# Optimization experiments

Measured on AMD Instinct MI355X. Metric: run time of the kernel, lower is better.

## Reference

```python
"""Two layers of a hybrid chunk-causal streaming encoder, one inference step for two request groups.

Layer: x += 0.5*SwiGLU1(RMSNorm(x)); x += W_out[concat(diffattn | multiscale pool | short gated conv)](RMSNorm(x)) with one combined
input projection W_in; x += 0.5*SwiGLU2(RMSNorm(x)). Final RMSNorm.

Inputs:
  x_prompt (BATCH, SEQ, D_MODEL), positions 0..SEQ-1, no history
  x_sample (DEC_BATCH, DEC_SEQ, D_MODEL), positions PAST_LEN..PAST_LEN+DEC_SEQ-1
  cache_k, cache_v (DEPTH, DEC_BATCH, PAST_LEN, A_HEADS, 2*A_HEAD_DIM): rotated keys [k1|k2] and values
  state_pool (DEPTH, DEC_BATCH, POOL_HIST, B_WIDTH): last 15 pooling-mixer input rows
  state_conv (DEPTH, DEC_BATCH, CONV_W-1, C_WIDTH): last 2 gated conv input rows
Returns (y_prompt, y_sample, k_prompt, v_prompt, pool_prompt, conv_prompt, k_sample, v_sample, pool_sample, conv_sample):
  y_prompt (BATCH, SEQ, D_MODEL); y_sample (DEC_BATCH, DEC_SEQ, D_MODEL)
  k_prompt, v_prompt (DEPTH, BATCH, SEQ, A_HEADS, 2*A_HEAD_DIM)
  pool_prompt (DEPTH, BATCH, POOL_HIST, B_WIDTH); conv_prompt (DEPTH, BATCH, CONV_W-1, C_WIDTH)
  k_sample, v_sample (DEPTH, DEC_BATCH, DEC_SEQ, A_HEADS, 2*A_HEAD_DIM)
  pool_sample (DEPTH, DEC_BATCH, POOL_HIST, B_WIDTH); conv_sample (DEPTH, DEC_BATCH, CONV_W-1, C_WIDTH)
"""
import math
import jax, jax.numpy as jnp
from jax import lax


D_MODEL = 1024
BATCH = 8
SEQ = 2048
DEPTH = 2
DEC_BATCH = 8
DEC_SEQ = 32
PAST_LEN = 4096

CHUNK = 64
QBLK = 128
D_MIX = D_MODEL
A_WIDTH = D_MIX // 2
A_HEAD_DIM = 64
A_HEADS = A_WIDTH // (2 * A_HEAD_DIM)
A_VDIM = 2 * A_HEAD_DIM
ATTN_SCALE = A_HEAD_DIM ** -0.5
B_WIDTH = D_MIX // 4
POOL_WINDOWS = (2, 4, 8, 16)
N_POOL_GROUPS = len(POOL_WINDOWS)
POOL_GROUP = B_WIDTH // N_POOL_GROUPS
POOL_HIST = max(POOL_WINDOWS) - 1
C_WIDTH = D_MIX // 4
CONV_W = 3
D_FF = 2816
ROPE_THETA = 10000.0
EPS = 1e-6
NEG_INF = -1e30
D_IN = 3 * A_WIDTH + B_WIDTH + 3 * C_WIDTH
SPLITS = [A_WIDTH, 2 * A_WIDTH, 3 * A_WIDTH, 3 * A_WIDTH + B_WIDTH,
          3 * A_WIDTH + B_WIDTH + C_WIDTH, 3 * A_WIDTH + B_WIDTH + 2 * C_WIDTH]


F32 = jnp.float32


def rmsnorm(x, g):
    xf = x.astype(F32)
    y = xf * lax.rsqrt(jnp.mean(xf * xf, axis=-1, keepdims=True) + EPS)
    return (y * g.astype(F32)).astype(x.dtype)


def swiglu(x, wg, wu, wd):
    return (jax.nn.silu(x @ wg) * (x @ wu)) @ wd


def rope(x, pos):
    half = A_HEAD_DIM // 2
    inv = jnp.power(ROPE_THETA, -jnp.arange(half, dtype=F32) / half)
    ang = pos.astype(F32)[:, None] * inv[None, :]
    cos = jnp.cos(ang)[None, :, None, None, :]
    sin = jnp.sin(ang)[None, :, None, None, :]
    xf = x.astype(F32)
    x1, x2 = xf[..., :half], xf[..., half:]
    return jnp.concatenate([x1 * cos - x2 * sin, x2 * cos + x1 * sin], axis=-1).astype(x.dtype)


def diff_attend(q, k, v, mask, lam):
    s = jnp.einsum('bqhcd,bkhcd->bhcqk', q.astype(F32), k) * ATTN_SCALE
    if mask is not None:
        s = jnp.where(mask, s, NEG_INF)
    p = jax.nn.softmax(s, axis=-1)
    a = p[:, :, 0] - lam * p[:, :, 1]
    return jnp.einsum('bhqk,bkhe->bqhe', a, v)


def pool_mix(u_ext, pos, w_pool, scale):
    bsz, tot, _ = u_ext.shape
    t = tot - POOL_HIST
    uf = u_ext.astype(F32)
    cs = jnp.concatenate([jnp.zeros((bsz, 1, B_WIDTH), F32), jnp.cumsum(uf, axis=1)], axis=1)
    cur = uf[:, POOL_HIST:]
    outs = []
    for gi, w in enumerate(POOL_WINDOWS):
        lo, hi = gi * POOL_GROUP, (gi + 1) * POOL_GROUP
        wsum = cs[:, POOL_HIST + 1:, lo:hi] - cs[:, POOL_HIST + 1 - w:POOL_HIST + 1 - w + t, lo:hi]
        cnt = jnp.minimum(pos + 1, w).astype(F32)[None, :, None]
        outs.append(wsum / cnt - cur[..., lo:hi])
    d = jnp.stack(outs, axis=2)
    y = jnp.einsum('btgc,gce->btge', d, w_pool.astype(F32)).reshape(bsz, t, B_WIDTH)
    return (y * scale.astype(F32)).astype(u_ext.dtype)


def short_conv(v_ext, w):
    t = v_ext.shape[1] - (CONV_W - 1)
    y = w[0] * v_ext[:, 0:t]
    for j in range(1, CONV_W):
        y = y + w[j] * v_ext[:, j:j + t]
    return y


def run_trunk(x, pos, cache_k, cache_v, state_pool, state_conv, p):
    bsz, t, _ = x.shape
    new_k, new_v, new_pool, new_conv = [], [], [], []
    for l in range(DEPTH):
        h = rmsnorm(x, p['norm_ffn1'][l])
        x = x + 0.5 * swiglu(h, p['ffn1_gate'][l], p['ffn1_up'][l], p['ffn1_down'][l])
        h = rmsnorm(x, p['norm_mix'][l])
        z = h @ p['w_in'][l]
        q, k, v, u, hc, bg, cg = jnp.split(z, SPLITS, axis=-1)
        q = rope(q.reshape(bsz, t, A_HEADS, 2, A_HEAD_DIM), pos)
        k = rope(k.reshape(bsz, t, A_HEADS, 2, A_HEAD_DIM), pos)
        v = v.reshape(bsz, t, A_HEADS, A_VDIM)
        lam_init = 0.8 - 0.6 * math.exp(-0.3 * l)
        lq1, lk1 = p['lambda_q1'][l].astype(F32), p['lambda_k1'][l].astype(F32)
        lq2, lk2 = p['lambda_q2'][l].astype(F32), p['lambda_k2'][l].astype(F32)
        lam = jnp.exp(jnp.sum(lq1 * lk1)) - jnp.exp(jnp.sum(lq2 * lk2)) + lam_init
        cv = cg * hc
        if cache_k is None:
            kf, vf = k.astype(F32), v.astype(F32)
            nblk = t // QBLK
            qb = q.reshape(bsz, nblk, QBLK, A_HEADS, 2, A_HEAD_DIM).swapaxes(0, 1)
            key_chunk = jnp.arange(t) // CHUNK

            def blk(args):
                qi, bi = args
                q_chunk = (bi * QBLK + jnp.arange(QBLK)) // CHUNK
                mask = key_chunk[None, :] <= q_chunk[:, None]
                return diff_attend(qi, kf, vf, mask, lam)

            o = lax.map(blk, (qb, jnp.arange(nblk)))
            o = o.swapaxes(0, 1).reshape(bsz, t, A_HEADS, A_VDIM)
            pool_ext = jnp.concatenate([jnp.zeros((bsz, POOL_HIST, B_WIDTH), u.dtype), u], axis=1)
            conv_ext = jnp.concatenate([jnp.zeros((bsz, CONV_W - 1, C_WIDTH), cv.dtype), cv], axis=1)
        else:
            past = cache_k.shape[2]
            ck = cache_k[l].reshape(bsz, past, A_HEADS, 2, A_HEAD_DIM)
            k_all = jnp.concatenate([ck.astype(F32), k.astype(F32)], axis=1)
            v_all = jnp.concatenate([cache_v[l].astype(F32), v.astype(F32)], axis=1)
            o = diff_attend(q, k_all, v_all, None, lam)
            pool_ext = jnp.concatenate([state_pool[l].astype(u.dtype), u], axis=1)
            conv_ext = jnp.concatenate([state_conv[l].astype(cv.dtype), cv], axis=1)
        o = rmsnorm(o, p['subln'][l]) * (1.0 - lam_init)
        y_attn = o.reshape(bsz, t, A_WIDTH).astype(x.dtype)
        y_pool = pool_mix(pool_ext, pos, p['pool_w'][l], p['pool_scale'][l])
        y_conv = bg * short_conv(conv_ext, p['conv_w'][l])
        mix = jnp.concatenate([y_attn, y_pool, y_conv], axis=-1) @ p['w_out'][l]
        x = x + mix
        h = rmsnorm(x, p['norm_ffn2'][l])
        x = x + 0.5 * swiglu(h, p['ffn2_gate'][l], p['ffn2_up'][l], p['ffn2_down'][l])
        new_k.append(k.reshape(bsz, t, A_HEADS, 2 * A_HEAD_DIM))
        new_v.append(v)
        new_pool.append(pool_ext[:, -POOL_HIST:])
        new_conv.append(conv_ext[:, -(CONV_W - 1):])
    x = rmsnorm(x, p['final_norm'])
    return x, jnp.stack(new_k), jnp.stack(new_v), jnp.stack(new_pool), jnp.stack(new_conv)


def setup_inputs(seed: int = 0) -> dict:
    key = jax.random.key(seed)
    ks = jax.random.split(key, 32)

    def nrm(k, shape, s):
        return jax.random.normal(k, shape, F32) * s

    def gain(k, shape):
        return 1.0 + 0.1 * jax.random.normal(k, shape, F32)

    return {
        'x_prompt': nrm(ks[0], (BATCH, SEQ, D_MODEL), 1.0),
        'x_sample': nrm(ks[1], (DEC_BATCH, DEC_SEQ, D_MODEL), 1.0),
        'cache_k': nrm(ks[2], (DEPTH, DEC_BATCH, PAST_LEN, A_HEADS, 2 * A_HEAD_DIM), 1.0),
        'cache_v': nrm(ks[3], (DEPTH, DEC_BATCH, PAST_LEN, A_HEADS, A_VDIM), 1.0),
        'state_pool': nrm(ks[4], (DEPTH, DEC_BATCH, POOL_HIST, B_WIDTH), 1.0),
        'state_conv': nrm(ks[5], (DEPTH, DEC_BATCH, CONV_W - 1, C_WIDTH), 1.0),
        'norm_ffn1': gain(ks[6], (DEPTH, D_MODEL)),
        'ffn1_gate': nrm(ks[7], (DEPTH, D_MODEL, D_FF), D_MODEL ** -0.5),
        'ffn1_up': nrm(ks[8], (DEPTH, D_MODEL, D_FF), D_MODEL ** -0.5),
        'ffn1_down': nrm(ks[9], (DEPTH, D_FF, D_MODEL), D_FF ** -0.5),
        'norm_mix': gain(ks[10], (DEPTH, D_MODEL)),
        'w_in': nrm(ks[11], (DEPTH, D_MODEL, D_IN), D_MODEL ** -0.5),
        'lambda_q1': nrm(ks[12], (DEPTH, A_HEAD_DIM), 0.1),
        'lambda_k1': nrm(ks[13], (DEPTH, A_HEAD_DIM), 0.1),
        'lambda_q2': nrm(ks[14], (DEPTH, A_HEAD_DIM), 0.1),
        'lambda_k2': nrm(ks[15], (DEPTH, A_HEAD_DIM), 0.1),
        'subln': gain(ks[16], (DEPTH, A_VDIM)),
        'pool_w': nrm(ks[17], (DEPTH, N_POOL_GROUPS, POOL_GROUP, POOL_GROUP), POOL_GROUP ** -0.5),
        'pool_scale': gain(ks[18], (DEPTH, B_WIDTH)),
        'conv_w': nrm(ks[19], (DEPTH, CONV_W, C_WIDTH), CONV_W ** -0.5),
        'w_out': nrm(ks[20], (DEPTH, D_MIX, D_MODEL), D_MIX ** -0.5),
        'norm_ffn2': gain(ks[21], (DEPTH, D_MODEL)),
        'ffn2_gate': nrm(ks[22], (DEPTH, D_MODEL, D_FF), D_MODEL ** -0.5),
        'ffn2_up': nrm(ks[23], (DEPTH, D_MODEL, D_FF), D_MODEL ** -0.5),
        'ffn2_down': nrm(ks[24], (DEPTH, D_FF, D_MODEL), D_FF ** -0.5),
        'final_norm': gain(ks[25], (D_MODEL,)),
    }


def reference(x_prompt, x_sample, cache_k, cache_v, state_pool, state_conv,
              norm_ffn1, ffn1_gate, ffn1_up, ffn1_down, norm_mix, w_in,
              lambda_q1, lambda_k1, lambda_q2, lambda_k2, subln, pool_w, pool_scale, conv_w,
              w_out, norm_ffn2, ffn2_gate, ffn2_up, ffn2_down, final_norm):
    p = {
        'norm_ffn1': norm_ffn1, 'ffn1_gate': ffn1_gate, 'ffn1_up': ffn1_up, 'ffn1_down': ffn1_down,
        'norm_mix': norm_mix, 'w_in': w_in,
        'lambda_q1': lambda_q1, 'lambda_k1': lambda_k1, 'lambda_q2': lambda_q2, 'lambda_k2': lambda_k2,
        'subln': subln, 'pool_w': pool_w, 'pool_scale': pool_scale, 'conv_w': conv_w, 'w_out': w_out,
        'norm_ffn2': norm_ffn2, 'ffn2_gate': ffn2_gate, 'ffn2_up': ffn2_up, 'ffn2_down': ffn2_down,
        'final_norm': final_norm,
    }
    pos_prompt = jnp.arange(x_prompt.shape[1], dtype=jnp.int32)
    pos_sample = PAST_LEN + jnp.arange(x_sample.shape[1], dtype=jnp.int32)
    y_prompt, k_prompt, v_prompt, pool_prompt, conv_prompt = run_trunk(
        x_prompt, pos_prompt, None, None, None, None, p)
    y_sample, k_sample, v_sample, pool_sample, conv_sample = run_trunk(
        x_sample, pos_sample, cache_k, cache_v, state_pool, state_conv, p)
    return (y_prompt, y_sample, k_prompt, v_prompt, pool_prompt, conv_prompt,
            k_sample, v_sample, pool_sample, conv_sample)
```

## Files before the change

### kernel.hip

```cpp
#include <hip/hip_runtime.h>
#include <hip/hip_cooperative_groups.h>
#include <cstdio>
#include <cstdint>
namespace pg8 {
#define PG8_LAS __attribute__((address_space(3)))
typedef unsigned short bf16_t;
typedef short bf16x8 __attribute__((ext_vector_type(8)));
typedef float f32x4 __attribute__((ext_vector_type(4)));
typedef unsigned u32x4 __attribute__((ext_vector_type(4)));
constexpr int BM = 256, BK = 64, HALF = 128, HTB = HALF * BK * 2  , STAGE_BYTES = 8 * HTB, NXCD = 8, WGM = 8;

__host__ __device__ __forceinline__ int lds_byte(int r, int c) { const int st = (r >> 4) * 2 + (c >> 5), rr = r & 15, cc = c & 31, ob = rr * 64 + cc * 2; return st * 1024 + (ob ^ (((ob >> 9) & 1) << 5)); }
__host__ __device__ __forceinline__ void stage_rc(int b, int& R, int& C) { const int st = b / 1024, sb = b % 1024, swz = sb ^ (((sb >> 9) & 1) << 5); R = (st >> 1) * 16 + swz / 64; C = (st & 1) * 32 + (swz % 64) / 2; }
__host__ __device__ __forceinline__ int perm32(int rho) { const int n = rho >> 4, i = rho & 15; return 8 * (i >> 2) + 4 * n + (i & 3); }

struct Unit { int pm, pn; };
struct Gemm { const bf16_t* A; const bf16_t* Bt; int M, N, K; };

struct StaticOrder {
    int nM, nN, nwg, G, c;
    __host__ __device__ __forceinline__ void init(int M, int N, int G_, int c_) { nM = M / BM; nN = N / BM; nwg = nM * nN; G = G_; c = c_; }
    __host__ __device__ __forceinline__ bool next(int i, Unit& u) const {
        const long L = (long)i * G + c; if (L >= nwg) return false;
        int wgid = (int)L; { const int q = nwg / NXCD, r = nwg % NXCD, xcd = wgid % NXCD, off = wgid / NXCD; wgid = (xcd < r ? xcd * (q + 1) : r * (q + 1) + (xcd - r) * q) + off; }
// ... 62 lines not shown
        const int col0 = u.pn * BM + wc * 32 + 4 * fq;
        if (BASE16) {
            u32x2 braw[2][4][2][2];
#pragma unroll
            for (int ai = 0; ai < 2; ++ai)
#pragma unroll
                for (int m = 0; m < 4; ++m) { const size_t ro = (size_t)(u.pm * BM + ai * HALF + wr * 64 + m * 16 + fr) * 1024;
#pragma unroll
                    for (int bj = 0; bj < 2; ++bj)
#pragma unroll
                        for (int n = 0; n < 2; ++n) braw[ai][m][bj][n] = *(const u32x2*)((const bf16_t*)baseP + ro + col0 + bj * HALF + n * 16); }
#pragma unroll
            for (int ai = 0; ai < 2; ++ai)
#pragma unroll
                for (int m = 0; m < 4; ++m)
#pragma unroll
                    for (int bj = 0; bj < 2; ++bj)
#pragma unroll
                        for (int n = 0; n < 2; ++n) { const u32x2 bw = braw[ai][m][bj][n]; f32x4 bv; bv[0] = __builtin_bit_cast(float, bw.x << 16); bv[1] = __builtin_bit_cast(float, bw.x & 0xffff0000u); bv[2] = __builtin_bit_cast(float, bw.y << 16); bv[3] = __builtin_bit_cast(float, bw.y & 0xffff0000u);
                            acc[ai][bj][m][n] = bv + acc[ai][bj][m][n] * scale; }
        }
#pragma unroll
        for (int ai = 0; ai < 2; ++ai)
#pragma unroll
            for (int m = 0; m < 4; ++m) {
                const int rl = ai * HALF + wr * 64 + m * 16 + fr; const size_t ro = (size_t)(u.pm * BM + rl) * 1024;
                float ss = 0.f;
#pragma unroll
                for (int bj = 0; bj < 2; ++bj)
#pragma unroll
                    for (int n = 0; n < 2; ++n) { const int c = col0 + bj * HALF + n * 16; f32x4 v;
                        if (BASE16) v = acc[ai][bj][m][n];
                        else { v = *(const f32x4*)((const float*)baseP + ro + c) + acc[ai][bj][m][n] * scale; acc[ai][bj][m][n] = v; }
                        if (out) { u32x2 w; w.x = cvt_pk_bf16(v[0], v[1]); w.y = cvt_pk_bf16(v[2], v[3]); *(u32x2*)(out + ro + c) = w; }
                        ss += (v[0] * v[0] + v[1] * v[1]) + (v[2] * v[2] + v[3] * v[3]); }
                ss += __builtin_bit_cast(float, __builtin_amdgcn_ds_swizzle(__builtin_bit_cast(int, ss), (16 << 10) | 0x1f));
                { float a = ss, b2 = ss; asm volatile("s_nop 1\n\tv_permlane32_swap_b32 %0, %1\n\ts_nop 1" : "+v"(a), "+v"(b2)); ss = a + b2; }
                if (fq == 0) P[rl * 4 + wc] = ss;
                if (!BASE16 && (m & 1)) asm volatile("" ::: "memory");
            }
        asm volatile("s_waitcnt lgkmcnt(0)\n\ts_barrier" ::: "memory");
        const int t = wid * 64 + lane;
        if (t < 256) { const float s = (P[t * 4] + P[t * 4 + 1]) + (P[t * 4 + 2] + P[t * 4 + 3]);
            __hip_atomic_store(slots + (size_t)(u.pm * BM + t) * 4 + u.pn, __builtin_bit_cast(unsigned, s), PG8_RLX_AGENT); }
        asm volatile("s_waitcnt vmcnt(0)" ::: "memory");
        if (wid < 4 && lane == 0) __hip_atomic_fetch_add(cnt, 1u, PG8_RLX_AGENT);
        if (wid == 0) {
            unsigned spins = 0;
            while ((unsigned)__builtin_amdgcn_readfirstlane(__hip_atomic_load(cnt, PG8_RLX_AGENT)) < 16u) { __builtin_amdgcn_s_sleep(2); if (++spins > (1u << 22)) break; }
            __builtin_amdgcn_fence(__ATOMIC_ACQUIRE, "agent");
        }
        asm volatile("s_waitcnt vmcnt(0) lgkmcnt(0)\n\ts_barrier" ::: "memory");
        if (t < 256) { const unsigned* sl = slots + (size_t)(u.pm * BM + t) * 4; float tot = 0.f;
#pragma unroll
            for (int k = 0; k < 4; ++k) tot += __builtin_bit_cast(float, __hip_atomic_load(sl + k, PG8_RLX_AGENT));
            S[t] = rstd_of(tot); }
        asm volatile("s_waitcnt lgkmcnt(0)\n\ts_barrier" ::: "memory");
        f32x4 g4[2][2];
#pragma unroll
        for (int bj = 0; bj < 2; ++bj)
#pragma unroll
            for (int n = 0; n < 2; ++n) g4[bj][n] = *(const f32x4*)(gain + col0 + bj * HALF + n * 16);
#pragma unroll
        for (int ai = 0; ai < 2; ++ai)
#pragma unroll
            for (int m = 0; m < 4; ++m) {
                const int rl = ai * HALF + wr * 64 + m * 16 + fr; const size_t ro = (size_t)(u.pm * BM + rl) * 1024; const float r = S[rl];
#pragma unroll
                for (int bj = 0; bj < 2; ++bj)
#pragma unroll
                    for (int n = 0; n < 2; ++n) { const int c = col0 + bj * HALF + n * 16; const f32x4 y = acc[ai][bj][m][n] * r * g4[bj][n];
                        if (hb) { u32x2 w; w.x = cvt_pk_bf16(y[0], y[1]); w.y = cvt_pk_bf16(y[2], y[3]); *(u32x2*)(hb + ro + c) = w; }
                        else *(f32x4*)(yout + ro + c) = y; }
            }
        asm volatile("s_waitcnt lgkmcnt(0)\n\ts_barrier" ::: "memory");
    }
};

struct EpiWin {
    static constexpr bool PERM = false, AFTER_DRAIN = false;
    unsigned char* ws; float* outp; int l; float qscale;
    __device__ __forceinline__ void operator()(const f32x4 (&acc)[2][2][4][2], const Unit& u, int wr, int wc, int fr, int fq) const {
        const int pn = u.pn;
        bf16_t* const Qb = (bf16_t*)(ws + WOFF_QB); bf16_t* const Kb = (bf16_t*)(ws + WOFF_KB); bf16_t* const Vb = (bf16_t*)(ws + WOFF_VB); bf16_t* const Zb = (bf16_t*)(ws + WOFF_ZB);
        const float* const rope = (const float*)(ws + WOFF_ROPE);
        float* const kP = outp + OOFF_KP + (size_t)l * 16384 * 512; float* const vP = outp + OOFF_VP + (size_t)l * 16384 * 512;
        float* const kS = outp + OOFF_KS + (size_t)l * 256 * 512; float* const vS = outp + OOFF_VS + (size_t)l * 256 * 512;
        float* const poolP = outp + OOFF_PP + (size_t)l * 8 * 15 * 256; float* const poolS = outp + OOFF_PS + (size_t)l * 8 * 15 * 256;
#pragma unroll
        for (int ai = 0; ai < 2; ++ai)
#pragma unroll
            for (int m = 0; m < 4; ++m) {
                const int row = u.pm * BM + ai * HALF + wr * 64 + m * 16 + fr;
                const bool smp = row >= 16384; const int rs = row - 16384;
                const int prow = smp ? 2048 + (rs & 31) : (row & 2047);
#pragma unroll
                for (int bj = 0; bj < 2; ++bj) {
                    const int dlo = 16 * (wc & 1) + 4 * fq, lc0 = 64 * (2 * bj + (wc >> 1)) + dlo;
                    const f32x4 a0 = acc[ai][bj][m][0], a1 = acc[ai][bj][m][1];
                    if (pn < 4) {
                        const f32x4 cs = *(const f32x4*)(rope + (size_t)prow * 64 + dlo), sn = *(const f32x4*)(rope + (size_t)prow * 64 + 32 + dlo);
                        const f32x4 r0 = a0 * cs - a1 * sn, r1 = a1 * cs + a0 * sn;
                        if (pn < 2) {
                            const int col = 256 * pn + lc0; bf16_t* q = Qb + (size_t)row * 512 + col;
                            u32x2 w0, w1; w0.x = cvt_pk_bf16(r0[0] * qscale, r0[1] * qscale); w0.y = cvt_pk_bf16(r0[2] * qscale, r0[3] * qscale);
                            w1.x = cvt_pk_bf16(r1[0] * qscale, r1[1] * qscale); w1.y = cvt_pk_bf16(r1[2] * qscale, r1[3] * qscale);
                            *(u32x2*)q = w0; *(u32x2*)(q + 32) = w1;
                        } else {
                            const int col = 256 * (pn - 2) + lc0; bf16_t* k = Kb + (size_t)row * 512 + col;
                            float* ko = smp ? kS + (size_t)rs * 512 + col : kP + (size_t)row * 512 + col;
                            *(f32x4*)ko = r0; *(f32x4*)(ko + 32) = r1;
                            u32x2 w0, w1; w0.x = cvt_pk_bf16(r0[0], r0[1]); w0.y = cvt_pk_bf16(r0[2], r0[3]); w1.x = cvt_pk_bf16(r1[0], r1[1]); w1.y = cvt_pk_bf16(r1[2], r1[3]);
                            *(u32x2*)k = w0; *(u32x2*)(k + 32) = w1;
                        }
                    } else if (pn < 6) {
                        const int col = 256 * (pn - 4) + lc0; bf16_t* v = Vb + (size_t)row * 512 + col;
                        float* vo = smp ? vS + (size_t)rs * 512 + col : vP + (size_t)row * 512 + col;
                        *(f32x4*)vo = a0; *(f32x4*)(vo + 32) = a1;
                        u32x2 w0, w1; w0.x = cvt_pk_bf16(a0[0], a0[1]); w0.y = cvt_pk_bf16(a0[2], a0[3]); w1.x = cvt_pk_bf16(a1[0], a1[1]); w1.y = cvt_pk_bf16(a1[2], a1[3]);
                        *(u32x2*)v = w0; *(u32x2*)(v + 32) = w1;
                    } else {
                        const int col = 256 * (pn - 6) + lc0; bf16_t* z = Zb + (size_t)row * 1024 + col;
                        u32x2 w0, w1; w0.x = cvt_pk_bf16(a0[0], a0[1]); w0.y = cvt_pk_bf16(a0[2], a0[3]); w1.x = cvt_pk_bf16(a1[0], a1[1]); w1.y = cvt_pk_bf16(a1[2], a1[3]);
                        *(u32x2*)z = w0; *(u32x2*)(z + 32) = w1;
                        if (pn == 6) {
                            if (smp) { const int b = rs >> 5, t = rs & 31; if (t >= 17) { float* po = poolS + (size_t)(b * 15 + t - 17) * 256 + lc0; *(f32x4*)po = a0; *(f32x4*)(po + 32) = a1; } }
                            else { const int b = row >> 11, t = row & 2047; if (t >= 2033) { float* po = poolP + (size_t)(b * 15 + t - 2033) * 256 + lc0; *(f32x4*)po = a0; *(f32x4*)(po + 32) = a1; } }
                        }
                    }
                }
                asm volatile("" ::: "memory");
            }
    }
};
template <class Epi, class Sched, bool ALIGN_EPI = false, bool SP2 = false>
__device__ __forceinline__ void gemm_phase(PG8_LAS unsigned char* lds, const Gemm g, const Sched& S, const Epi& E) {
    int tid_l = threadIdx.x; asm volatile("" : "+v"(tid_l)); const int tid = tid_l, wid = __builtin_amdgcn_readfirstlane(tid >> 6), lane = tid & 63, wr = wid >> 2, wc = wid & 3, fr = lane & 15, fq = lane >> 4;
    const int K = g.K, nt = K / BK;
    unsigned voffA[2], voffB[2];
#pragma unroll
    for (int i = 0; i < 2; ++i) { int R, C; stage_rc(tid * 16 + i * 8192, R, C); const int Rb = Epi::PERM ? ((R & ~31) + perm32(R & 31)) : R;
        voffA[i] = (unsigned)(R * K + C) * 2u; voffB[i] = (unsigned)(Rb * K + C) * 2u; }
    const size_t kstep = (size_t)(BK * 2);
    const size_t hstep = (size_t)HALF * K * 2;
    const size_t tstep = 2 * hstep;
    const unsigned ldsw = (unsigned)wid * 1024u;
    const int aoff = lds_byte(wr * 64 + fr, fq * 8), boff = lds_byte(wc * 32 + fr, fq * 8);
#define PG8_SA(b, h) (((b) * 2 + (h)) * HTB)
#define PG8_SB(b, h) ((4 + (b) * 2 + (h)) * HTB)
#define PG8_STAGE(bufoff, gbase, voff) do { _Pragma("unroll") for (int _i = 0; _i < 2; ++_i) \
        __builtin_amdgcn_global_load_lds((const unsigned*)((const char*)(gbase) + (voff)[_i]), (PG8_LAS unsigned*)(lds + (bufoff) + ldsw + _i * 8192), 16, 0, 0); } while (0)
#define PG8_LDA(dst, b, h) do { _Pragma("unroll") for (int m = 0; m < 4; ++m) _Pragma("unroll") for (int k = 0; k < 2; ++k) dst[m][k] = *(const PG8_LAS bf16x8*)(lds + PG8_SA(b, h) + aoff + m * 2048 + k * 1024); } while (0)
#define PG8_LDB(dst, b, h) do { _Pragma("unroll") for (int n = 0; n < 2; ++n) _Pragma("unroll") for (int k = 0; k < 2; ++k) dst[n][k] = *(const PG8_LAS bf16x8*)(lds + PG8_SB(b, h) + boff + n * 2048 + k * 1024); } while (0)
#define PG8_MMA(ai, bj, At, Bt) do { __builtin_amdgcn_s_setprio(1); _Pragma("unroll") for (int m = 0; m < 4; ++m) _Pragma("unroll") for (int n = 0; n < 2; ++n) _Pragma("unroll") for (int k = 0; k < 2; ++k) \
        acc[ai][bj][m][n] = __builtin_amdgcn_mfma_f32_16x16x32_bf16(Bt[n][k], At[m][k], acc[ai][bj][m][n], 0, 0, 0); __builtin_amdgcn_s_setprio(0); } while (0)
#define PG8_WAIT_V(n) asm volatile("s_waitcnt vmcnt(" #n ")" ::: "memory")
#define PG8_WAIT_L(n) asm volatile("s_waitcnt lgkmcnt(" #n ")" ::: "memory")
#define PG8_BAR __builtin_amdgcn_s_barrier()
#define PG8_SCHED __builtin_amdgcn_sched_barrier(0)
    Unit cur, nxt; int ui = 0;
    if (!S.next(0, cur)) return;
    f32x4 acc[2][2][4][2];
#pragma unroll
    for (int a = 0; a < 2; ++a)
#pragma unroll
        for (int b = 0; b < 2; ++b)
#pragma unroll
            for (int m = 0; m < 4; ++m)
#pragma unroll
                for (int n = 0; n < 2; ++n) acc[a][b][m][n] = (f32x4){0.f, 0.f, 0.f, 0.f};
    bf16x8 At[4][2], B0[2][2], B1[2][2];
    const char* cA = (const char*)g.A + (size_t)cur.pm * tstep; const char* cB = (const char*)g.Bt + (size_t)cur.pn * tstep;
    S.a_ready(cur);
    if constexpr (SP2) {
        PG8_STAGE(PG8_SB(0, 0), cB, voffB); PG8_STAGE(PG8_SB(0, 1), cB + hstep, voffB); PG8_STAGE(PG8_SA(0, 0), cA, voffA); PG8_STAGE(PG8_SA(0, 1), cA + hstep, voffA);
        if (wr == 1) PG8_BAR;
        PG8_WAIT_V(2); PG8_BAR;
        PG8_STAGE(PG8_SB(1, 0), cB + kstep, voffB); PG8_STAGE(PG8_SA(1, 0), cA + kstep, voffA); PG8_STAGE(PG8_SB(1, 1), cB + hstep + kstep, voffB);
        PG8_WAIT_V(6); PG8_BAR;
    } else {
        PG8_STAGE(PG8_SB(0, 0), cB, voffB); PG8_STAGE(PG8_SA(0, 0), cA, voffA); PG8_STAGE(PG8_SB(0, 1), cB + hstep, voffB); PG8_STAGE(PG8_SA(0, 1), cA + hstep, voffA);
        if (wr == 1) PG8_BAR;
        PG8_WAIT_V(4); PG8_BAR;
        PG8_STAGE(PG8_SB(1, 0), cB + kstep, voffB); PG8_STAGE(PG8_SA(1, 0), cA + kstep, voffA); PG8_STAGE(PG8_SB(1, 1), cB + hstep + kstep, voffB);
        PG8_WAIT_V(6); PG8_BAR;
    }
    for (;;) {
        const bool has_next = S.next(ui + 1, nxt);
        const char* nA = has_next ? (const char*)g.A + (size_t)nxt.pm * tstep : cA; const char* nB = has_next ? (const char*)g.Bt + (size_t)nxt.pn * tstep : cB;
        for (int t = 0; t < nt; t += 2) {
            const bool last = (t == nt - 2);
            const char* a1 = cA + (size_t)(t + 1) * kstep;
            const char* a2 = last ? nA : cA + (size_t)(t + 2) * kstep; const char* b2 = last ? nB : cB + (size_t)(t + 2) * kstep;
            const char* a3 = a2 + kstep; const char* b3 = b2 + kstep;
            if (last && has_next) S.a_ready(nxt);
            if constexpr (SP2) {
            PG8_LDB(B0, 0, 0); PG8_LDB(B1, 0, 1); PG8_SCHED; PG8_LDA(At, 0, 0); PG8_STAGE(PG8_SA(1, 1), a1 + hstep, voffA);
            PG8_WAIT_V(8); PG8_WAIT_L(0); PG8_BAR; PG8_MMA(0, 0, At, B0); PG8_MMA(0, 1, At, B1); PG8_BAR; PG8_SCHED;
            PG8_LDA(At, 0, 1); PG8_STAGE(PG8_SB(0, 0), b2, voffB); PG8_STAGE(PG8_SB(0, 1), b2 + hstep, voffB); PG8_STAGE(PG8_SA(0, 0), a2, voffA);
            PG8_WAIT_V(8); PG8_WAIT_L(0); PG8_BAR; PG8_MMA(1, 0, At, B0); PG8_MMA(1, 1, At, B1); PG8_BAR; PG8_SCHED;
            PG8_LDB(B0, 1, 0); PG8_LDB(B1, 1, 1); PG8_SCHED; PG8_LDA(At, 1, 0); PG8_STAGE(PG8_SA(0, 1), a2 + hstep, voffA);
            PG8_WAIT_V(8); PG8_WAIT_L(0); PG8_BAR; PG8_MMA(0, 0, At, B0); PG8_MMA(0, 1, At, B1); PG8_BAR; PG8_SCHED;
            PG8_LDA(At, 1, 1); PG8_STAGE(PG8_SB(1, 0), b3, voffB); PG8_STAGE(PG8_SB(1, 1), b3 + hstep, voffB); PG8_STAGE(PG8_SA(1, 0), a3, voffA);
            PG8_WAIT_V(8); PG8_WAIT_L(0); PG8_BAR; PG8_MMA(1, 0, At, B0); PG8_MMA(1, 1, At, B1); PG8_BAR; PG8_SCHED;
            } else {
            PG8_LDB(B0, 0, 0); PG8_SCHED; PG8_LDA(At, 0, 0); PG8_STAGE(PG8_SA(1, 1), a1 + hstep, voffA);
            PG8_WAIT_L(8); PG8_BAR; PG8_WAIT_L(0); PG8_MMA(0, 0, At, B0); PG8_BAR; PG8_SCHED;
            PG8_LDB(B1, 0, 1); PG8_STAGE(PG8_SB(0, 0), b2, voffB);
            PG8_BAR; PG8_WAIT_L(0); PG8_MMA(0, 1, At, B1); PG8_BAR;
            PG8_LDA(At, 0, 1); PG8_STAGE(PG8_SA(0, 0), a2, voffA);
            PG8_BAR; PG8_WAIT_L(0); PG8_MMA(1, 0, At, B0); PG8_BAR; PG8_SCHED;
// ... 233 lines not shown
  #undef GAPB
  #undef EX
  #undef VRD
  #undef KRD
  #undef STEP
  #undef ENDW
  {auto rr=__builtin_amdgcn_permlane32_swap(__float_as_uint(l_reg),__float_as_uint(l_reg),false,false);l_reg=__uint_as_float(rr[0])+__uint_as_float(rr[1]);}
  if(hi==0)wsf[32+r32]=l_reg;asm volatile("s_waitcnt lgkmcnt(0)":::"memory");
  float rli[16];
  #pragma unroll
  for(int r=0;r<16;++r)rli[r]=__builtin_amdgcn_rcpf(wsf[32+crow(r,hi)]);
  bf16*Ow=O+(rowbase+q0+wid*QBLK)*PO;
  { bf16*stg=(bf16*)(shm+LDS_OST)+wid*2048;
    #pragma unroll
    for(int r=0;r<16;++r){const int orow=crow(r,hi);
      #pragma unroll
      for(int d0=0;d0<2;++d0)stg[orow*64+d0*32+r32]=__float2bfloat16(o[d0][r]*rli[r]);}
    asm volatile("s_waitcnt lgkmcnt(0)":::"memory");
    #pragma unroll
    for(int i=0;i<4;++i){const int row=i*8+(lane>>3),ch=lane&7; const u32x4 v=*(const u32x4*)(stg+row*64+ch*8); ATTN_STORE16(Ow+(long)row*PO+ch*8,v);} }
  asm volatile("s_waitcnt lgkmcnt(0)\n\ts_barrier":::"memory");
  #undef DMA_K
  #undef DMA_V
  #undef CMASK
  #undef START
  #undef RESC
  #undef ROT
}
#undef SBAR
#undef WAIT_BAR
}
namespace cg = cooperative_groups;
#define LAS __attribute__((address_space(3)))
typedef unsigned short bf16;
typedef unsigned v4u __attribute__((ext_vector_type(4)));
typedef unsigned v2u __attribute__((ext_vector_type(2)));
typedef float f32x4 __attribute__((ext_vector_type(4)));
typedef float f32x2 __attribute__((ext_vector_type(2)));
typedef float f32x16 __attribute__((ext_vector_type(16)));
typedef short bf16x8 __attribute__((ext_vector_type(8)));

constexpr int NWAVES = 8;
constexpr int D = 1024, MP = 16384, MS = 256, M = MP + MS, FF = 2816, DIN = 2560;
constexpr float EPS = 1e-6f;
constexpr float C2 = 0.125f * 1.4426950408889634f;
constexpr size_t OFF_Y = 0, OFF_KP = 17039360, OFF_VP = 33816576, OFF_PP = 50593792, OFF_CP = 50655232, OFF_KS = 50663424, OFF_VS = 50925568, OFF_PS = 51187712, OFF_CS = 51249152, OUT_TOTAL = 51257344;
constexpr size_t MiB = 1u << 20;
constexpr size_t WS_ROPE = 1 * MiB, WS_POOLWT = 2 * MiB, WS_W = 4 * MiB, WL = 40 * MiB;
constexpr size_t W_GU1 = 0, W_D1 = 11 * MiB, W_IN = 16 * MiB + MiB / 2, W_OUT = 21 * MiB + MiB / 2, W_GU2 = 23 * MiB + MiB / 2, W_D2 = 34 * MiB + MiB / 2;
constexpr size_t WS_X = 84 * MiB, WS_H = 149 * MiB, WS_MIX = 182 * MiB, WS_ACT = 215 * MiB;
constexpr size_t WS_QB = 215 * MiB, WS_KB = 232 * MiB, WS_VB = 249 * MiB, WS_ZB = 266 * MiB;
constexpr size_t WS_OB = 305 * MiB, WS_OPART = 338 * MiB, WS_ML = 347 * MiB, WS_END = 352 * MiB;
static_assert(WS_ROPE == pg8::WOFF_ROPE && WS_QB == pg8::WOFF_QB && WS_KB == pg8::WOFF_KB && WS_VB == pg8::WOFF_VB && WS_ZB == pg8::WOFF_ZB && OFF_KP == pg8::OOFF_KP && OFF_VP == pg8::OOFF_VP && OFF_PP == pg8::OOFF_PP && OFF_KS == pg8::OOFF_KS && OFF_VS == pg8::OOFF_VS && OFF_PS == pg8::OOFF_PS, "offsets");
static_assert(WS_ACT + (size_t)M * FF * 2 <= WS_OB && WS_ZB + (size_t)M * 1024 * 2 <= WS_OB && WS_X + (size_t)M * D * 4 <= WS_H && WS_H + (size_t)M * D * 2 <= WS_MIX && WS_MIX + (size_t)M * D * 2 <= WS_ACT, "ws map");
static_assert(WS_OB + (size_t)M * 1024 * 2 <= WS_OPART && WS_OPART + (size_t)32 * 2 * 9 * 32 * 128 * 4 <= WS_ML && WS_ML + (size_t)32 * 2 * 9 * 32 * 2 * 4 <= WS_END, "ws map 2");
constexpr int LDS_BYTES = 147456;
constexpr size_t CTL_BYTES = 262144, CTL_CNT = 65536;
constexpr size_t WS_SLOTP = 350 * MiB, WS_SLOTS = 351 * MiB;

__device__ __forceinline__ unsigned pk2(float lo, float hi) { f32x2 v = {lo, hi}; typedef __bf16 b2 __attribute__((ext_vector_type(2))); b2 b = __builtin_convertvector(v, b2); return __builtin_bit_cast(unsigned, b); }
__device__ __forceinline__ float bf2f(unsigned short b) { return __builtin_bit_cast(float, (unsigned)b << 16); }
__device__ __forceinline__ bf16x8 pack8(f32x4 a, f32x4 b) { v4u w; w.x = pk2(a.x, a.y); w.y = pk2(a.z, a.w); w.z = pk2(b.x, b.y); w.w = pk2(b.z, b.w); return __builtin_bit_cast(bf16x8, w); }
__device__ __forceinline__ int crow(int r, int hi) { return (r & 3) + 8 * (r >> 2) + 4 * hi; }
__device__ __forceinline__ void xhalf_pair(float m, float& a, float& b) { a = m; b = m; asm volatile("s_nop 1\n\tv_permlane32_swap_b32 %0, %1\n\ts_nop 1" : "+v"(a), "+v"(b)); }
__device__ __forceinline__ float xhalf_max(float m) { float a, b; xhalf_pair(m, a, b); return fmaxf(a, b); }
__device__ __forceinline__ float xhalf_sum(float m) { float a, b; xhalf_pair(m, a, b); return a + b; }
template <int O> __device__ __forceinline__ float swz_xor(float v) { return __builtin_bit_cast(float, __builtin_amdgcn_ds_swizzle(__builtin_bit_cast(int, v), (O << 10) | 0x1f)); }
__device__ __forceinline__ float wave_sum(float v) {
    v += swz_xor<1>(v); v += swz_xor<2>(v); v += swz_xor<4>(v); v += swz_xor<8>(v); v += swz_xor<16>(v);
    return xhalf_sum(v);
}
#define LDS_WAIT() asm volatile("s_waitcnt lgkmcnt(0)" ::: "memory")

struct Params { const float* in[26]; float* out; unsigned char* ws; };
typedef const __attribute__((address_space(4))) unsigned char* karg_ptr;
__device__ __forceinline__ karg_ptr kargs() { karg_ptr k = (karg_ptr)__builtin_amdgcn_kernarg_segment_ptr(); asm volatile("" : "+s"(k)); return k; }
__device__ __forceinline__ const float* KIN(int i) { return *(const float* const __attribute__((address_space(4)))*)(kargs() + 8 * i); }
__device__ __forceinline__ float* KOUT() { return *(float* const __attribute__((address_space(4)))*)(kargs() + 8 * 26); }
__device__ __forceinline__ unsigned char* KWS() { return *(unsigned char* const __attribute__((address_space(4)))*)(kargs() + 8 * 27); }

template <int MODE> __device__ __forceinline__ int wmap(int nl, int row_off) {
    if (MODE == 0) return row_off + nl;
    if (MODE == 1) return (nl >> 7) * 256 + (nl & 127) + row_off;
    const int u = nl >> 8, lc = nl & 255, A = lc >> 6, n = (lc >> 5) & 1, B = (lc >> 4) & 1, f = lc & 15;
    return u * 256 + 128 * (A >> 1) + 32 * (2 * (A & 1) + B) + 16 * n + f;
}
template <int MODE> __device__ __forceinline__ void transpose_item(const float* W, int K, int N, bf16* WT, int row_off, LAS float* scr, int item, int lane) {
    const int nblk = N / 32, kb = item / nblk, nb = item % nblk, k0 = 64 * kb, n0 = 32 * nb;
#pragma unroll 8
    for (int i = 0; i < 32; ++i) { const int kk = 2 * i + (lane >> 5); scr[kk * 33 + (lane & 31)] = W[(size_t)(k0 + kk) * N + n0 + (lane & 31)]; }
    LDS_WAIT(); asm volatile("" ::: "memory");
    const int c = lane & 7;
#pragma unroll
    for (int j = 0; j < 4; ++j) { const int n = (lane >> 3) + 8 * j; const LAS float* s = scr + (8 * c) * 33 + n;
        v4u o; o.x = pk2(s[0 * 33], s[1 * 33]); o.y = pk2(s[2 * 33], s[3 * 33]); o.z = pk2(s[4 * 33], s[5 * 33]); o.w = pk2(s[6 * 33], s[7 * 33]);
        *(v4u*)(WT + (size_t)wmap<MODE>(n0 + n, row_off) * K + k0 + 8 * c) = o; }
    LDS_WAIT(); asm volatile("" ::: "memory");
}
__device__ __forceinline__ void prologue(LAS unsigned char* lds, int gw, int NGW, int wave, int lane) {
    LAS float* scr = (LAS float*)(lds + wave * 16384);
    constexpr int I_F = 16 * 88, I_IN = 16 * 80, I_OUT = 16 * 32, I_L = 6 * I_F + I_IN + I_OUT;
    for (int it = gw; it < 2 * I_L; it += NGW) {
        const int l = it / I_L; int r = it % I_L;
        unsigned char* wl = KWS() + WS_W + (size_t)l * WL;
        if (r < I_F) { transpose_item<1>(KIN(7) + (size_t)l * D * FF, D, FF, (bf16*)(wl + W_GU1), 0, scr, r, lane); continue; } r -= I_F;
        if (r < I_F) { transpose_item<1>(KIN(8) + (size_t)l * D * FF, D, FF, (bf16*)(wl + W_GU1), 128, scr, r, lane); continue; } r -= I_F;
        if (r < I_F) { transpose_item<0>(KIN(9) + (size_t)l * D * FF, FF, D, (bf16*)(wl + W_D1), 0, scr, r, lane); continue; } r -= I_F;
        if (r < I_IN) { transpose_item<2>(KIN(11) + (size_t)l * D * DIN, D, DIN, (bf16*)(wl + W_IN), 0, scr, r, lane); continue; } r -= I_IN;
        if (r < I_OUT) { transpose_item<0>(KIN(20) + (size_t)l * D * D, D, D, (bf16*)(wl + W_OUT), 0, scr, r, lane); continue; } r -= I_OUT;
        if (r < I_F) { transpose_item<1>(KIN(22) + (size_t)l * D * FF, D, FF, (bf16*)(wl + W_GU2), 0, scr, r, lane); continue; } r -= I_F;
        if (r < I_F) { transpose_item<1>(KIN(23) + (size_t)l * D * FF, D, FF, (bf16*)(wl + W_GU2), 128, scr, r, lane); continue; } r -= I_F;
        transpose_item<0>(KIN(24) + (size_t)l * D * FF, FF, D, (bf16*)(wl + W_D2), 0, scr, r, lane);
    }
    float* rope = (float*)(KWS() + WS_ROPE);
    for (int i = gw * 64 + lane; i < 2080 * 32; i += NGW * 64) {
        const int pr = i >> 5, d = i & 31; const int pos = pr < 2048 ? pr : 4096 + (pr - 2048);
        const float inv = exp2f(-(float)d * (13.287712379549449f / 32.0f));
        const float ang = (float)pos * inv;
        const double rev = (double)ang * 0.15915494309189535; const float fr = (float)(rev - __builtin_rint(rev));
        rope[pr * 64 + d] = __builtin_amdgcn_cosf(fr); rope[pr * 64 + 32 + d] = __builtin_amdgcn_sinf(fr);
    }
    bf16* pwt_ = (bf16*)(KWS() + WS_POOLWT);
    for (int i = gw * 64 + lane; i < 2 * 4 * 64 * 64; i += NGW * 64) {
        const int c = i & 63, e = (i >> 6) & 63, lg = i >> 12;
        pwt_[i] = (bf16)(pk2(KIN(17)[(size_t)lg * 4096 + c * 64 + e], 0.f) & 0xffffu);
    }
}
template <bool FINAL> __device__ __forceinline__ void norm_rows(const float* srcP, const float* srcS, const float* g, bf16* H, float* outf, int gw, int NGW, int lane) {
    const f32x4* g4 = (const f32x4*)g + lane;
    f32x4 gv[4];
#pragma unroll
    for (int j = 0; j < 4; ++j) gv[j] = g4[64 * j];
    for (int m = gw; m < M; m += NGW) {
        const float* xr = (m < MP) ? srcP + (size_t)m * D : srcS + (size_t)(m - MP) * D;
        const f32x4* x4 = (const f32x4*)xr + lane;
        f32x4 v[4]; float s = 0.f;
#pragma unroll
        for (int j = 0; j < 4; ++j) { v[j] = x4[64 * j]; s += (v[j].x * v[j].x + v[j].y * v[j].y) + (v[j].z * v[j].z + v[j].w * v[j].w); }
        const float rstd = 1.0f / sqrtf(wave_sum(s) * (1.0f / D) + EPS);
        if (FINAL) {
            f32x4* o4 = (f32x4*)(outf + (size_t)m * D) + lane;
#pragma unroll
            for (int j = 0; j < 4; ++j) o4[64 * j] = v[j] * rstd * gv[j];
        } else {
            v2u* o2 = (v2u*)(H + (size_t)m * D) + lane;
#pragma unroll
            for (int j = 0; j < 4; ++j) { const f32x4 y = v[j] * rstd * gv[j]; v2u w; w.x = pk2(y.x, y.y); w.y = pk2(y.z, y.w); o2[64 * j] = w; }
        }
    }
}
__device__ __forceinline__ f32x16 mfma32(bf16x8 a, bf16x8 b, f32x16 c) { return __builtin_amdgcn_mfma_f32_32x32x16_bf16(a, b, c, 0, 0, 0); }


template <bool BASE16, int K> __device__ __forceinline__ void skinny_part1(LAS unsigned char* lds, const bf16* A, const bf16* Bt, const void* base, bf16* out, float scale,
                                            unsigned* slots, unsigned* cnt8, int tile, int tid) {
    const int lane = tid & 63, r32 = lane & 31, hi = lane >> 5, wid = __builtin_amdgcn_readfirstlane(tid >> 6);
    LAS float* R = (LAS float*)lds;
    LAS float* PARK = (LAS float*)(lds + 131072);
    const int rt = tile >> 5, ct = tile & 31, kw = K >> 3, k0 = wid * kw;
    const int e = tid * 2, row = e >> 5, col = e & 31;
    const size_t o = (size_t)(rt * 32 + row) * 1024 + ct * 32 + col;
    f32x2 bv; if (BASE16) { const unsigned bw = *(const unsigned*)((const bf16*)base + o); bv.x = bf2f(bw & 0xffff); bv.y = bf2f(bw >> 16); } else bv = *(const f32x2*)((const float*)base + o);
    const bf16* ap = A + (size_t)(rt * 32 + r32) * K + wid * 16 + hi * 8; const bf16* bp = Bt + (size_t)(ct * 32 + r32) * K + wid * 16 + hi * 8; (void)k0;
    f32x16 acc;
#pragma unroll
    for (int r = 0; r < 16; ++r) acc[r] = 0.f;
    constexpr int NST = K / 128, UB = (NST % 11 == 0) ? 11 : 8;
#pragma unroll 1
// ... 557 lines not shown
```

Baseline: 1.894 ms.

## Compute RoPE in-register and permute W_in columns for contiguous epilogue stores

The input-projection epilogue now computes the RoPE cos/sin values in registers with hardware sin/cos on fractional revolutions, replacing loads from a precomputed table in workspace. The weight-transpose column mapping is changed so each lane's accumulator holds both rotary halves of a head dimension pair and 8 contiguous output columns. That lets Q/K/V/Z be written as 16-byte vector stores instead of two 8-byte stores. The cost is extra transcendental ALU work per element, and hardware sin/cos may lose accuracy at large positions such as 4096+.

```diff
diff --git a/kernel.hip b/kernel.hip
--- a/kernel.hip
+++ b/kernel.hip
@@ -168,51 +168,55 @@
     unsigned char* ws; float* outp; int l; float qscale;
     __device__ __forceinline__ void operator()(const f32x4 (&acc)[2][2][4][2], const Unit& u, int wr, int wc, int fr, int fq) const {
         const int pn = u.pn;
+        float invrev[2][4];
+#pragma unroll
+        for (int n = 0; n < 2; ++n)
+#pragma unroll
+            for (int j = 0; j < 4; ++j) invrev[n][j] = exp2f(-(float)(8 * fq + 4 * n + j) * (13.287712379549449f / 32.0f)) * 0.15915494309189535f;
         bf16_t* const Qb = (bf16_t*)(ws + WOFF_QB); bf16_t* const Kb = (bf16_t*)(ws + WOFF_KB); bf16_t* const Vb = (bf16_t*)(ws + WOFF_VB); bf16_t* const Zb = (bf16_t*)(ws + WOFF_ZB);
-        const float* const rope = (const float*)(ws + WOFF_ROPE);
         float* const kP = outp + OOFF_KP + (size_t)l * 16384 * 512; float* const vP = outp + OOFF_VP + (size_t)l * 16384 * 512;
         float* const kS = outp + OOFF_KS + (size_t)l * 256 * 512; float* const vS = outp + OOFF_VS + (size_t)l * 256 * 512;
         float* const poolP = outp + OOFF_PP + (size_t)l * 8 * 15 * 256; float* const poolS = outp + OOFF_PS + (size_t)l * 8 * 15 * 256;
+        const int c0 = 64 * wc + 8 * fq;
 #pragma unroll
         for (int ai = 0; ai < 2; ++ai)
 #pragma unroll
             for (int m = 0; m < 4; ++m) {
                 const int row = u.pm * BM + ai * HALF + wr * 64 + m * 16 + fr;
                 const bool smp = row >= 16384; const int rs = row - 16384;
-                const int prow = smp ? 2048 + (rs & 31) : (row & 2047);
+                f32x4 v[2][2];
+                if (pn < 4) {
+                    const float posf = (float)(smp ? 4096 + (rs & 31) : (row & 2047));
+#pragma unroll
+                    for (int n = 0; n < 2; ++n) { f32x4 cs, sn;
+#pragma unroll
+                        for (int j = 0; j < 4; ++j) { const float rev = posf * invrev[n][j]; const float fr_ = rev - __builtin_rintf(rev); cs[j] = __builtin_amdgcn_cosf(fr_); sn[j] = __builtin_amdgcn_sinf(fr_); }
+                        const f32x4 lo = acc[ai][0][m][n], hi = acc[ai][1][m][n];
+                        v[0][n] = lo * cs - hi * sn; v[1][n] = hi * cs + lo * sn; }
+                } else {
+#pragma unroll
+                    for (int bj = 0; bj < 2; ++bj)
+#pragma unroll
+                        for (int n = 0; n < 2; ++n) v[bj][n] = acc[ai][bj][m][n];
+                }
 #pragma unroll
                 for (int bj = 0; bj < 2; ++bj) {
-                    const int dlo = 16 * (wc & 1) + 4 * fq, lc0 = 64 * (2 * bj + (wc >> 1)) + dlo;
-                    const f32x4 a0 = acc[ai][bj][m][0], a1 = acc[ai][bj][m][1];
-                    if (pn < 4) {
-                        const f32x4 cs = *(const f32x4*)(rope + (size_t)prow * 64 + dlo), sn = *(const f32x4*)(rope + (size_t)prow * 64 + 32 + dlo);
-                        const f32x4 r0 = a0 * cs - a1 * sn, r1 = a1 * cs + a0 * sn;
-                        if (pn < 2) {
-                            const int col = 256 * pn + lc0; bf16_t* q = Qb + (size_t)row * 512 + col;
-                            u32x2 w0, w1; w0.x = cvt_pk_bf16(r0[0] * qscale, r0[1] * qscale); w0.y = cvt_pk_bf16(r0[2] * qscale, r0[3] * qscale);
-                            w1.x = cvt_pk_bf16(r1[0] * qscale, r1[1] * qscale); w1.y = cvt_pk_bf16(r1[2] * qscale, r1[3] * qscale);
-                            *(u32x2*)q = w0; *(u32x2*)(q + 32) = w1;
-                        } else {
-                            const int col = 256 * (pn - 2) + lc0; bf16_t* k = Kb + (size_t)row * 512 + col;
-                            float* ko = smp ? kS + (size_t)rs * 512 + col : kP + (size_t)row * 512 + col;
-                            *(f32x4*)ko = r0; *(f32x4*)(ko + 32) = r1;
-                            u32x2 w0, w1; w0.x = cvt_pk_bf16(r0[0], r0[1]); w0.y = cvt_pk_bf16(r0[2], r0[3]); w1.x = cvt_pk_bf16(r1[0], r1[1]); w1.y = cvt_pk_bf16(r1[2], r1[3]);
-                            *(u32x2*)k = w0; *(u32x2*)(k + 32) = w1;
-                        }
-                    } else if (pn < 6) {
-                        const int col = 256 * (pn - 4) + lc0; bf16_t* v = Vb + (size_t)row * 512 + col;
-                        float* vo = smp ? vS + (size_t)rs * 512 + col : vP + (size_t)row * 512 + col;
-                        *(f32x4*)vo = a0; *(f32x4*)(vo + 32) = a1;
-                        u32x2 w0, w1; w0.x = cvt_pk_bf16(a0[0], a0[1]); w0.y = cvt_pk_bf16(a0[2], a0[3]); w1.x = cvt_pk_bf16(a1[0], a1[1]); w1.y = cvt_pk_bf16(a1[2], a1[3]);
-                        *(u32x2*)v = w0; *(u32x2*)(v + 32) = w1;
+                    const int lc = c0 + 32 * bj; const f32x4 x0 = v[bj][0], x1 = v[bj][1];
+                    if (pn < 2) {
+                        bf16_t* q = Qb + (size_t)row * 512 + 256 * pn + lc;
+                        u32x4 w; w.x = cvt_pk_bf16(x0[0] * qscale, x0[1] * qscale); w.y = cvt_pk_bf16(x0[2] * qscale, x0[3] * qscale); w.z = cvt_pk_bf16(x1[0] * qscale, x1[1] * qscale); w.w = cvt_pk_bf16(x1[2] * qscale, x1[3] * qscale);
+                        *(u32x4*)q = w;
                     } else {
-                        const int col = 256 * (pn - 6) + lc0; bf16_t* z = Zb + (size_t)row * 1024 + col;
-                        u32x2 w0, w1; w0.x = cvt_pk_bf16(a0[0], a0[1]); w0.y = cvt_pk_bf16(a0[2], a0[3]); w1.x = cvt_pk_bf16(a1[0], a1[1]); w1.y = cvt_pk_bf16(a1[2], a1[3]);
-                        *(u32x2*)z = w0; *(u32x2*)(z + 32) = w1;
-                        if (pn == 6) {
-                            if (smp) { const int b = rs >> 5, t = rs & 31; if (t >= 17) { float* po = poolS + (size_t)(b * 15 + t - 17) * 256 + lc0; *(f32x4*)po = a0; *(f32x4*)(po + 32) = a1; } }
-                            else { const int b = row >> 11, t = row & 2047; if (t >= 2033) { float* po = poolP + (size_t)(b * 15 + t - 2033) * 256 + lc0; *(f32x4*)po = a0; *(f32x4*)(po + 32) = a1; } }
-                        }
+                        u32x4 w; w.x = cvt_pk_bf16(x0[0], x0[1]); w.y = cvt_pk_bf16(x0[2], x0[3]); w.z = cvt_pk_bf16(x1[0], x1[1]); w.w = cvt_pk_bf16(x1[2], x1[3]);
+                        if (pn < 4) { const int col = 256 * (pn - 2) + lc; float* ko = smp ? kS + (size_t)rs * 512 + col : kP + (size_t)row * 512 + col;
+                            *(f32x4*)ko = x0; *(f32x4*)(ko + 4) = x1; *(u32x4*)(Kb + (size_t)row * 512 + col) = w; }
+                        else if (pn < 6) { const int col = 256 * (pn - 4) + lc; float* vo = smp ? vS + (size_t)rs * 512 + col : vP + (size_t)row * 512 + col;
+                            *(f32x4*)vo = x0; *(f32x4*)(vo + 4) = x1; *(u32x4*)(Vb + (size_t)row * 512 + col) = w; }
+                        else { *(u32x4*)(Zb + (size_t)row * 1024 + 256 * (pn - 6) + lc) = w;
+                            if (pn == 6) {
+                                if (smp) { const int b = rs >> 5, t = rs & 31; if (t >= 17) { float* po = poolS + (size_t)(b * 15 + t - 17) * 256 + lc; *(f32x4*)po = x0; *(f32x4*)(po + 4) = x1; } }
+                                else { const int b = row >> 11, t = row & 2047; if (t >= 2033) { float* po = poolP + (size_t)(b * 15 + t - 2033) * 256 + lc; *(f32x4*)po = x0; *(f32x4*)(po + 4) = x1; } }
+                            } }
                     }
                 }
                 asm volatile("" ::: "memory");
@@ -612,8 +616,8 @@
 template <int MODE> __device__ __forceinline__ int wmap(int nl, int row_off) {
     if (MODE == 0) return row_off + nl;
     if (MODE == 1) return (nl >> 7) * 256 + (nl & 127) + row_off;
-    const int u = nl >> 8, lc = nl & 255, A = lc >> 6, n = (lc >> 5) & 1, B = (lc >> 4) & 1, f = lc & 15;
-    return u * 256 + 128 * (A >> 1) + 32 * (2 * (A & 1) + B) + 16 * n + f;
+    const int u = nl >> 8, lc = nl & 255, hc = lc >> 6, bjx = (lc >> 5) & 1, fqx = (lc >> 3) & 3, n = (lc >> 2) & 1, j = lc & 3;
+    return u * 256 + 128 * bjx + 32 * hc + 16 * n + 4 * fqx + j;
 }
 template <int MODE> __device__ __forceinline__ void transpose_item(const float* W, int K, int N, bf16* WT, int row_off, LAS float* scr, int item, int lane) {
     const int nblk = N / 32, kb = item / nblk, nb = item % nblk, k0 = 64 * kb, n0 = 32 * nb;
```

Result: faster. 1.851 ms (-2.3%).
